# Optimization experiments

Measured on AMD Instinct MI355X. Metric: run time of the kernel, lower is better.

The kernel has to match this reference:

```python
"""One inference step of a 2-layer hybrid streaming encoder trunk (Hymba-style parallel head groups).

Each layer: x += W_out[ retention_group(n) || shortconv_group(n) ] with n = RMSNorm(x), where both
head groups read slices of ONE combined input projection of n; then x += SqReLU-MLP(RMSNorm(x)).
A final RMSNorm is applied. Retention is multi-scale per-head exponential decay (RetNet), computed in
its chunkwise-recurrent form (chunks of CHUNK frames, scan over chunks) with rotary q/k and a
per-head group norm + swish output gate. The short-conv group computes B * conv3(C * h) with a causal
depthwise width-3 convolution.

Inputs:
  x_prompt   (BATCH, SEQ, D_MODEL)            first SEQ frames of BATCH new streams, positions 0..SEQ-1
  x_sample   (DEC_BATCH, DEC_SEQ, D_MODEL)     next frames of running streams, positions PAST_LEN..PAST_LEN+DEC_SEQ-1
  state_ret  (DEPTH, DEC_BATCH, N_RET_HEADS, RET_HEAD_DIM, RET_HEAD_DIM)  retention state after PAST_LEN frames
  state_conv (DEPTH, DEC_BATCH, CONV_K-1, CONV_WIDTH)   last 2 conv-input rows (C*h) of the past
  weights (stacked over DEPTH where per-layer).
Returns tuple:
  (y_prompt         (BATCH, SEQ, D_MODEL),
   y_sample         (DEC_BATCH, DEC_SEQ, D_MODEL),
   new_ret_prompt   (DEPTH, BATCH, N_RET_HEADS, RET_HEAD_DIM, RET_HEAD_DIM),
   new_conv_prompt  (DEPTH, BATCH, CONV_K-1, CONV_WIDTH),
   new_ret_sample   (DEPTH, DEC_BATCH, N_RET_HEADS, RET_HEAD_DIM, RET_HEAD_DIM),
   new_conv_sample  (DEPTH, DEC_BATCH, CONV_K-1, CONV_WIDTH))
"""
import jax, jax.numpy as jnp
from jax import lax

D_MODEL = 1024
BATCH = 8
SEQ = 4096
DEPTH = 2
DEC_BATCH = 16
DEC_SEQ = 16
PAST_LEN = 2048

CHUNK = 64
MIX_WIDTH = D_MODEL
RET_WIDTH = MIX_WIDTH // 2
CONV_WIDTH = MIX_WIDTH - RET_WIDTH
N_RET_HEADS = 4
RET_HEAD_DIM = RET_WIDTH // N_RET_HEADS
CONV_K = 3
D_FF = 4 * D_MODEL
ROPE_BASE = 10000.0
RMS_EPS = 1e-6
GN_EPS = 1e-5
IN_COLS = 4 * RET_WIDTH + 3 * CONV_WIDTH
SPLITS = [RET_WIDTH, 2 * RET_WIDTH, 3 * RET_WIDTH, 4 * RET_WIDTH,
          4 * RET_WIDTH + CONV_WIDTH, 4 * RET_WIDTH + 2 * CONV_WIDTH]


def rms_norm(x, w):
    xf = x.astype(jnp.float32)
    y = xf * lax.rsqrt(jnp.mean(xf * xf, axis=-1, keepdims=True) + RMS_EPS)
    return (y * w.astype(jnp.float32)).astype(x.dtype)


def retention_log_decay():
    return jnp.log(1.0 - jnp.exp2(-5.0 - jnp.arange(N_RET_HEADS, dtype=jnp.float32)))


def rope(x, pos):
    half = RET_HEAD_DIM // 2
    inv = ROPE_BASE ** (-jnp.arange(half, dtype=jnp.float32) / half)
    ang = pos.astype(jnp.float32)[:, None] * inv[None, :]
    cos = jnp.cos(ang)[None, :, None, :]
    sin = jnp.sin(ang)[None, :, None, :]
    x1, x2 = x[..., :half], x[..., half:]
    return jnp.concatenate([x1 * cos - x2 * sin, x1 * sin + x2 * cos], axis=-1)


def retention_chunkwise(q, k, v, r0, chunk):
    """o_n = sum_{m<=n} gamma^(n-m) (q_n . k_m) v_m, via chunkwise recurrence.
    q, k, v (B, L, H, d) float32; r0 (B, H, d, d). Returns o (B, L, H, d), final state."""
    b, l, h, d = q.shape
    nc = l // chunk

    def to_chunks(t):
        return t.reshape(b, nc, chunk, h, d).transpose(1, 0, 3, 2, 4)

    lg = retention_log_decay()
    idx = jnp.arange(chunk, dtype=jnp.float32)
    diff = idx[:, None] - idx[None, :]
    causal = diff >= 0
    dmat = jnp.where(causal[None], jnp.exp(jnp.where(causal, diff, 0.0)[None] * lg[:, None, None]), 0.0)
    q_dec = jnp.exp((idx[None, :] + 1.0) * lg[:, None])
    k_dec = jnp.exp((chunk - 1.0 - idx[None, :]) * lg[:, None])
    chunk_dec = jnp.exp(chunk * lg)

    def step(r, qkv):
        qc, kc, vc = qkv
        s = jnp.einsum('bhnd,bhmd->bhnm', qc, kc) * dmat[None]
        o = (jnp.einsum('bhnm,bhmv->bhnv', s, vc)
             + jnp.einsum('bhnd,bhdv->bhnv', qc * q_dec[None, :, :, None], r))
        r = (r * chunk_dec[None, :, None, None]
             + jnp.einsum('bhmd,bhmv->bhdv', kc * k_dec[None, :, :, None], vc))
        return r, o

    r_final, o = lax.scan(step, r0, (to_chunks(q), to_chunks(k), to_chunks(v)))
    o = o.transpose(1, 0, 3, 2, 4).reshape(b, l, h, d)
    return o, r_final


def hybrid_layer(x, pos, r0, conv_buf, chunk, ln1_w, w_in, conv_w, ret_norm_w, w_out,
                 ln2_w, w_up, w_down):
    b, l, _ = x.shape
    n = rms_norm(x, ln1_w)
    proj = n @ w_in
    q, k, v, g, gate_b, gate_c, hc = jnp.split(proj, SPLITS, axis=-1)

    shp = (b, l, N_RET_HEADS, RET_HEAD_DIM)
    qf = rope(q.reshape(shp).astype(jnp.float32), pos)
    kf = rope(k.reshape(shp).astype(jnp.float32), pos) * (RET_HEAD_DIM ** -0.5)
    vf = v.reshape(shp).astype(jnp.float32)
    o, r_new = retention_chunkwise(qf, kf, vf, r0.astype(jnp.float32), chunk)
    mu = jnp.mean(o, axis=-1, keepdims=True)
    oc = o - mu
    o = oc * lax.rsqrt(jnp.mean(oc * oc, axis=-1, keepdims=True) + GN_EPS)
    o = o.reshape(b, l, RET_WIDTH) * ret_norm_w.astype(jnp.float32)
    ret_out = (jax.nn.silu(g.astype(jnp.float32)) * o).astype(x.dtype)

    u = gate_c * hc
    padded = jnp.concatenate([conv_buf.astype(u.dtype), u], axis=1)
    z = padded[:, 0:l] * conv_w[:, 0]
    for j in range(1, CONV_K):
        z = z + padded[:, j:j + l] * conv_w[:, j]
    conv_out = gate_b * z
    new_buf = padded[:, l:]

    x = x + jnp.concatenate([ret_out, conv_out], axis=-1) @ w_out

    h2 = rms_norm(x, ln2_w)
    x = x + jnp.square(jax.nn.relu(h2 @ w_up)) @ w_down
    return x, r_new, new_buf


def setup_inputs(seed: int = 0) -> dict:
    key = jax.random.key(seed)
    ks = jax.random.split(key, 13)
    f32 = jnp.float32
    nrm = jax.random.normal
    return {
        "x_prompt": nrm(ks[0], (BATCH, SEQ, D_MODEL), f32),
        "x_sample": nrm(ks[1], (DEC_BATCH, DEC_SEQ, D_MODEL), f32),
        "state_ret": 0.1 * nrm(ks[2], (DEPTH, DEC_BATCH, N_RET_HEADS, RET_HEAD_DIM, RET_HEAD_DIM), f32),
        "state_conv": nrm(ks[3], (DEPTH, DEC_BATCH, CONV_K - 1, CONV_WIDTH), f32),
        "ln1_w": 1.0 + 0.02 * nrm(ks[4], (DEPTH, D_MODEL), f32),
        "w_in": nrm(ks[5], (DEPTH, D_MODEL, IN_COLS), f32) * D_MODEL ** -0.5,
        "conv_w": nrm(ks[6], (DEPTH, CONV_WIDTH, CONV_K), f32) * CONV_K ** -0.5,
        "ret_norm_w": 1.0 + 0.02 * nrm(ks[7], (DEPTH, RET_WIDTH), f32),
        "w_out": nrm(ks[8], (DEPTH, MIX_WIDTH, D_MODEL), f32) * MIX_WIDTH ** -0.5,
        "ln2_w": 1.0 + 0.02 * nrm(ks[9], (DEPTH, D_MODEL), f32),
        "w_mlp_up": nrm(ks[10], (DEPTH, D_MODEL, D_FF), f32) * D_MODEL ** -0.5,
        "w_mlp_down": nrm(ks[11], (DEPTH, D_FF, D_MODEL), f32) * D_FF ** -0.5,
        "ln_f_w": 1.0 + 0.02 * nrm(ks[12], (D_MODEL,), f32),
    }


def reference(x_prompt, x_sample, state_ret, state_conv, ln1_w, w_in, conv_w, ret_norm_w,
              w_out, ln2_w, w_mlp_up, w_mlp_down, ln_f_w):
    b_p, l_p, _ = x_prompt.shape
    b_s, l_s, _ = x_sample.shape
    pos_p = jnp.arange(l_p)
    pos_s = PAST_LEN + jnp.arange(l_s)
    chunk_p = min(CHUNK, l_p)
    chunk_s = l_s

    xp, xs = x_prompt, x_sample
    ret_p, conv_p, ret_s, conv_s = [], [], [], []
    for i in range(DEPTH):
        r0_p = jnp.zeros((b_p, N_RET_HEADS, RET_HEAD_DIM, RET_HEAD_DIM), jnp.float32)
        buf0_p = jnp.zeros((b_p, CONV_K - 1, CONV_WIDTH), x_prompt.dtype)
        xp, rp, bp = hybrid_layer(xp, pos_p, r0_p, buf0_p, chunk_p, ln1_w[i], w_in[i], conv_w[i],
                                  ret_norm_w[i], w_out[i], ln2_w[i], w_mlp_up[i], w_mlp_down[i])
        xs, rs, bs = hybrid_layer(xs, pos_s, state_ret[i], state_conv[i], chunk_s, ln1_w[i], w_in[i],
                                  conv_w[i], ret_norm_w[i], w_out[i], ln2_w[i], w_mlp_up[i],
                                  w_mlp_down[i])
        ret_p.append(rp)
        conv_p.append(bp)
        ret_s.append(rs)
        conv_s.append(bs)

    y_prompt = rms_norm(xp, ln_f_w)
    y_sample = rms_norm(xs, ln_f_w)
    new_ret_prompt = jnp.stack(ret_p).astype(state_ret.dtype)
    new_conv_prompt = jnp.stack(conv_p).astype(state_conv.dtype)
    new_ret_sample = jnp.stack(ret_s).astype(state_ret.dtype)
    new_conv_sample = jnp.stack(conv_s).astype(state_conv.dtype)
    return (y_prompt, y_sample, new_ret_prompt, new_conv_prompt, new_ret_sample, new_conv_sample)
```

## Files before the change

### kernel.hip

```cpp
#include <hip/hip_runtime.h>
#include <hip/hip_cooperative_groups.h>
#include <cstdio>
#include <cstdint>
namespace cg = cooperative_groups;
namespace pg8 {
#define PG8_LAS __attribute__((address_space(3)))
typedef unsigned short bf16_t;
typedef short bf16x8 __attribute__((ext_vector_type(8)));
typedef float f32x4 __attribute__((ext_vector_type(4)));
typedef unsigned u32x4 __attribute__((ext_vector_type(4)));
constexpr int BM = 256, BK = 64, HALF = 128, HTB = HALF * BK * 2  , STAGE_BYTES = 8 * HTB, NXCD = 8, WGM = 8;

__host__ __device__ __forceinline__ int lds_byte(int r, int c) { const int st = (r >> 4) * 2 + (c >> 5), rr = r & 15, cc = c & 31, ob = rr * 64 + cc * 2; return st * 1024 + (ob ^ (((ob >> 9) & 1) << 5)); }
__host__ __device__ __forceinline__ void stage_rc(int b, int& R, int& C) { const int st = b / 1024, sb = b % 1024, swz = sb ^ (((sb >> 9) & 1) << 5); R = (st >> 1) * 16 + swz / 64; C = (st & 1) * 32 + (swz % 64) / 2; }
__host__ __device__ __forceinline__ int perm32(int rho) { const int n = rho >> 4, i = rho & 15; return 8 * (i >> 2) + 4 * n + (i & 3); }

struct Unit { int pm, pn, idx; };
struct Gemm { const bf16_t* A; const bf16_t* Bt; int M, N, K, Kloop; };

struct StaticOrder {
    int nM, nN, nwg, G, c;
    __host__ __device__ __forceinline__ void init(int M, int N, int G_, int c_) { nM = M / BM; nN = N / BM; nwg = nM * nN; G = G_; c = c_; }
    __host__ __device__ __forceinline__ void map(int L, int& pm, int& pn) const {
        int wgid = L; { const int q = nwg / NXCD, r = nwg % NXCD, xcd = wgid % NXCD, off = wgid / NXCD; wgid = (xcd < r ? xcd * (q + 1) : r * (q + 1) + (xcd - r) * q) + off; }
        const int nig = WGM * nN, gid = wgid / nig, fm = gid * WGM, gsz = (nM - fm) < WGM ? (nM - fm) : WGM;
        pm = fm + ((wgid % nig) % gsz); pn = (wgid % nig) / gsz;
    }
    __host__ __device__ __forceinline__ bool next(int i, Unit& u) const {
        const long L = (long)i * G + c; if (L >= nwg) return false;
        int wgid = (int)L; { const int q = nwg / NXCD, r = nwg % NXCD, xcd = wgid % NXCD, off = wgid / NXCD; wgid = (xcd < r ? xcd * (q + 1) : r * (q + 1) + (xcd - r) * q) + off; }
        const int nig = WGM * nN, gid = wgid / nig, fm = gid * WGM, gsz = (nM - fm) < WGM ? (nM - fm) : WGM;
        u.pm = fm + ((wgid % nig) % gsz); u.pn = (wgid % nig) / gsz; u.idx = i; return true;
    }
    __device__ __forceinline__ void a_ready(const Unit&) const {}
    __device__ __forceinline__ void done(const Unit&) const {}
};

__device__ __forceinline__ unsigned cvt_pk_bf16(float lo, float hi) { unsigned r; asm volatile("v_cvt_pk_bf16_f32 %0, %1, %2" : "=v"(r) : "v"(lo), "v"(hi)); return r; }
typedef float f32x2 __attribute__((ext_vector_type(2)));

constexpr int DM = 1024, NBATCH = 8, SEQ = 4096, DEPTH = 2, DBATCH = 16, DSEQ = 16, PAST = 2048;
constexpr int MP = NBATCH * SEQ, MS = DBATCH * DSEQ, MT = MP + MS;
constexpr int NIN = 3584, DFF = 4096, LDP = 3072;
constexpr float RMS_EPS = 1e-6f, GN_EPS = 1e-5f;

__device__ __forceinline__ void store8bf(bf16_t* p, const f32x4 a, const f32x4 b) {
    u32x4 w; w.x = cvt_pk_bf16(a[0], a[1]); w.y = cvt_pk_bf16(a[2], a[3]); w.z = cvt_pk_bf16(b[0], b[1]); w.w = cvt_pk_bf16(b[2], b[3]);
    *(u32x4*)p = w;
}
__device__ __forceinline__ float row_rstd(const float* ssp, int r) {
    const f32x4* sp = (const f32x4*)(ssp + (size_t)r * 16);
    const f32x4 s0 = sp[0], s1 = sp[1], s2 = sp[2], s3 = sp[3];
    const f32x4 s = (s0 + s1) + (s2 + s3);
    const float tot = (s[0] + s[1]) + (s[2] + s[3]);
    return __builtin_amdgcn_rsqf(tot * (1.0f / DM) + RMS_EPS);
}
__device__ __forceinline__ float silu_f(float x) { return x * __builtin_amdgcn_rcpf(1.0f + __builtin_amdgcn_exp2f(-1.4426950408889634f * x)); }

struct EpiIn {
    static constexpr bool PERM = true, AFTER_DRAIN = false;
    bf16_t* proj; const PG8_LAS float* rbuf; float* nconv_p; float* nconv_s;
    __device__ __forceinline__ void operator()(f32x4 (&acc)[2][2][4][2], const Unit& u, int wr, int wc, int fr, int fq) const {
        const int pn = u.pn, tcol = wc * 32 + 8 * fq;
        const PG8_LAS float* rb = rbuf + u.idx * BM + wr * 64 + fr;
        if (pn < 4) {
            const int i0 = 32 * (wc & 1) + 8 * fq;
            float ir[8];
#pragma unroll
            for (int e = 0; e < 8; ++e) ir[e] = __builtin_amdgcn_exp2f(-(float)(i0 + e) * (13.287712379549449f / 64.0f)) * 0.15915494309189535f;
            const int dcol = (pn < 2 ? 0 : 512) + 128 * (2 * (pn & 1) + (wc >> 1)) + i0;
#pragma unroll
            for (int ai = 0; ai < 2; ++ai)
#pragma unroll
                for (int m = 0; m < 4; ++m) {
                    const int r = u.pm * BM + ai * HALF + wr * 64 + m * 16 + fr;
                    const float rs = rb[ai * HALF + m * 16];
                    float fp = (float)(r < MP ? (r & (SEQ - 1)) : PAST + (r & (DSEQ - 1)));
                    asm volatile("" : "+v"(fp) :: "memory");
                    f32x4 o1[2], o2[2];
#pragma unroll
                    for (int n = 0; n < 2; ++n)
#pragma unroll
                        for (int e = 0; e < 4; ++e) {
                            const float rev = fp * ir[4 * n + e], f = __builtin_amdgcn_fractf(rev);
                            const float c = __builtin_amdgcn_cosf(f), s = __builtin_amdgcn_sinf(f);
                            const float x1 = acc[ai][0][m][n][e] * rs, x2 = acc[ai][1][m][n][e] * rs;
                            o1[n][e] = x1 * c - x2 * s; o2[n][e] = x1 * s + x2 * c;
                        }
                    bf16_t* prow = proj + (size_t)r * LDP + dcol;
                    store8bf(prow, o1[0], o1[1]); store8bf(prow + 64, o2[0], o2[1]);
                }
        } else {
#pragma unroll
            for (int ai = 0; ai < 2; ++ai)
#pragma unroll
                for (int m = 0; m < 4; ++m) {
                    const int r = u.pm * BM + ai * HALF + wr * 64 + m * 16 + fr;
                    const float rs = rb[ai * HALF + m * 16];
                    const f32x4 a0 = acc[ai][0][m][0] * rs, a1 = acc[ai][0][m][1] * rs, b0 = acc[ai][1][m][0] * rs, b1 = acc[ai][1][m][1] * rs;
                    bf16_t* prow = proj + (size_t)r * LDP;
                    if (pn < 10) {
                        f32x4 x0 = a0, x1 = a1, y0 = b0, y1 = b1;
                        if (pn == 6 || pn == 7) {
#pragma unroll
                            for (int e = 0; e < 4; ++e) { x0[e] = silu_f(x0[e]); x1[e] = silu_f(x1[e]); y0[e] = silu_f(y0[e]); y1[e] = silu_f(y1[e]); }
                        }
                        const int dcol = 256 * pn + tcol;
                        store8bf(prow + dcol, x0, x1); store8bf(prow + dcol + 128, y0, y1);
                    } else {
                        const f32x4 u0 = a0 * b0, u1 = a1 * b1;
                        const int cc = 128 * (pn - 10) + tcol;
                        store8bf(prow + 2560 + cc, u0, u1);
                        if (r < MP) { const int t = r & (SEQ - 1); if (t >= SEQ - 2) { float* d = nconv_p + (size_t)((r >> 12) * 2 + (t - (SEQ - 2))) * 512 + cc; *(f32x4*)d = u0; *(f32x4*)(d + 4) = u1; } }
                        else { const int t = r & (DSEQ - 1); if (t >= DSEQ - 2) { float* d = nconv_s + (size_t)(((r - MP) >> 4) * 2 + (t - (DSEQ - 2))) * 512 + cc; *(f32x4*)d = u0; *(f32x4*)(d + 4) = u1; } }
                    }
                }
        }
    }
};
struct EpiRes {
    static constexpr bool PERM = false, AFTER_DRAIN = false;
    const float* xs_main; const float* xs_tail; float* X; bf16_t* xb; float* ssp;
    __device__ __forceinline__ void operator()(f32x4 (&acc)[2][2][4][2], const Unit& u, int wr, int wc, int fr, int fq) const {
        typedef unsigned u32x2v __attribute__((ext_vector_type(2)));
        const int cb = u.pn * BM + wc * 32 + 4 * fq;
#pragma unroll
        for (int g = 0; g < 4; ++g) {
            const int ai = g >> 1, mb = (g & 1) * 2;
            const int r0 = u.pm * BM + ai * HALF + wr * 64 + mb * 16 + fr;
            const float* xs = (r0 < MP ? xs_main + (size_t)r0 * DM : xs_tail + (size_t)(r0 - MP) * DM) + cb;
            f32x4 xv[2][2][2];
#pragma unroll
            for (int m = 0; m < 2; ++m)
#pragma unroll
                for (int bj = 0; bj < 2; ++bj)
#pragma unroll
                    for (int n = 0; n < 2; ++n) xv[m][bj][n] = *(const f32x4*)(xs + (size_t)m * 16 * DM + bj * HALF + n * 16);
#pragma unroll
            for (int m = 0; m < 2; ++m) {
                const int r = r0 + m * 16;
                float ss = 0.f;
#pragma unroll
                for (int bj = 0; bj < 2; ++bj)
#pragma unroll
                    for (int n = 0; n < 2; ++n) {
                        const int c = cb + bj * HALF + n * 16;
                        const f32x4 v = xv[m][bj][n] + acc[ai][bj][mb + m][n];
                        *(f32x4*)(X + (size_t)r * DM + c) = v;
                        u32x2v w; w.x = cvt_pk_bf16(v[0], v[1]); w.y = cvt_pk_bf16(v[2], v[3]);
                        *(u32x2v*)(xb + (size_t)r * DM + c) = w;
                        ss += (v[0] * v[0] + v[1] * v[1]) + (v[2] * v[2] + v[3] * v[3]);
                    }
                ss += __shfl_xor(ss, 16); ss += __shfl_xor(ss, 32);
                if (fq == 0) ssp[(size_t)r * 16 + 4 * u.pn + wc] = ss;
            }
            asm volatile("" ::: "memory");
        }
    }
};
struct EpiUp {
    static constexpr bool PERM = true, AFTER_DRAIN = false;
    bf16_t* H; const PG8_LAS float* rbuf;
    __device__ __forceinline__ void operator()(f32x4 (&acc)[2][2][4][2], const Unit& u, int wr, int wc, int fr, int fq) const {
        const PG8_LAS float* rb = rbuf + u.idx * BM + wr * 64 + fr;
#pragma unroll
        for (int ai = 0; ai < 2; ++ai)
#pragma unroll
            for (int m = 0; m < 4; ++m) {
                const int r = u.pm * BM + ai * HALF + wr * 64 + m * 16 + fr;
                const float rs = rb[ai * HALF + m * 16];
                bf16_t* hrow = H + (size_t)r * DFF + u.pn * BM + wc * 32 + 8 * fq;
#pragma unroll
                for (int bj = 0; bj < 2; ++bj) {
                    f32x4 v0 = acc[ai][bj][m][0] * rs, v1 = acc[ai][bj][m][1] * rs;
#pragma unroll
                    for (int e = 0; e < 4; ++e) { const float p = fmaxf(v0[e], 0.f), q = fmaxf(v1[e], 0.f); v0[e] = p * p; v1[e] = q * q; }
                    store8bf(hrow + bj * HALF, v0, v1);
                }
            }
    }
};
template <class Sched> __device__ __forceinline__ void rstd_prepass(PG8_LAS float* rbuf, const float* ssp, const Sched& S) {
    int tid = threadIdx.x; asm volatile("" : "+v"(tid));
    const int row = tid >> 1, half = tid & 1;
    Unit u;
    for (int i = 0; S.next(i, u); ++i) {
        const f32x4* sp = (const f32x4*)(ssp + (size_t)(u.pm * BM + row) * 16 + half * 8);
        const f32x4 a = sp[0], b = sp[1];
        float t = ((a[0] + a[1]) + (a[2] + a[3])) + ((b[0] + b[1]) + (b[2] + b[3]));
        t += __shfl_xor(t, 1);
        if (half == 0) rbuf[i * BM + row] = __builtin_amdgcn_rsqf(t * (1.0f / DM) + RMS_EPS);
    }
    __syncthreads();
}
struct SliceOrder {
    int first, nN, c;
    __device__ __forceinline__ bool next(int i, Unit& u) const { const int idx = c - first; u.pm = MP / BM; u.pn = idx; u.idx = 0; return i == 0 && idx >= 0 && idx < nN; }
    __device__ __forceinline__ void a_ready(const Unit&) const {}
    __device__ __forceinline__ void done(const Unit&) const {}
};
__device__ __forceinline__ void ld16_coh(const f32x4* p, f32x4 (&t)[16]) {
    const f32x4 *p0 = p, *p1 = p + 256, *p2 = p + 512, *p3 = p + 768;
    asm volatile(
        "global_load_dwordx4 %0, %16, off sc1\n\tglobal_load_dwordx4 %1, %16, off offset:1024 sc1\n\tglobal_load_dwordx4 %2, %16, off offset:2048 sc1\n\tglobal_load_dwordx4 %3, %16, off offset:3072 sc1\n\t"
        "global_load_dwordx4 %4, %17, off sc1\n\tglobal_load_dwordx4 %5, %17, off offset:1024 sc1\n\tglobal_load_dwordx4 %6, %17, off offset:2048 sc1\n\tglobal_load_dwordx4 %7, %17, off offset:3072 sc1\n\t"
        "global_load_dwordx4 %8, %18, off sc1\n\tglobal_load_dwordx4 %9, %18, off offset:1024 sc1\n\tglobal_load_dwordx4 %10, %18, off offset:2048 sc1\n\tglobal_load_dwordx4 %11, %18, off offset:3072 sc1\n\t"
        "global_load_dwordx4 %12, %19, off sc1\n\tglobal_load_dwordx4 %13, %19, off offset:1024 sc1\n\tglobal_load_dwordx4 %14, %19, off offset:2048 sc1\n\tglobal_load_dwordx4 %15, %19, off offset:3072 sc1\n\t"
        "s_waitcnt vmcnt(0)"
        : "=&v"(t[0]), "=&v"(t[1]), "=&v"(t[2]), "=&v"(t[3]), "=&v"(t[4]), "=&v"(t[5]), "=&v"(t[6]), "=&v"(t[7]),
          "=&v"(t[8]), "=&v"(t[9]), "=&v"(t[10]), "=&v"(t[11]), "=&v"(t[12]), "=&v"(t[13]), "=&v"(t[14]), "=&v"(t[15])
        : "v"(p0), "v"(p1), "v"(p2), "v"(p3) : "memory");
}
template <class E> struct SplitEpi {
    static constexpr bool PERM = E::PERM, AFTER_DRAIN = false;
    E e; float* part; unsigned* cnt; int slice, nsl;
    __device__ __forceinline__ void operator()(f32x4 (&acc)[2][2][4][2], const Unit& u, int wr, int wc, int fr, int fq) const {
        const int wid = wr * 4 + wc, lane = fq * 16 + fr;
        f32x4* base = (f32x4*)part + (size_t)(u.pn * 8 + wid) * 32 * 64 + lane;
        const size_t sstride = (size_t)16 * 8 * 32 * 64;
        f32x4* dst = base + (size_t)slice * sstride;
#pragma unroll
        for (int q = 0; q < 32; ++q) asm volatile("global_store_dwordx4 %0, %1, off sc1\n\ts_nop 2" :: "v"(dst + q * 64), "v"(acc[q >> 4][(q >> 3) & 1][(q >> 1) & 3][q & 1]) : "memory");
        asm volatile("s_waitcnt vmcnt(0)" ::: "memory");
        unsigned old = 0u;
        if (lane == 0) old = __hip_atomic_fetch_add(cnt + u.pn * 8 + wid, 1u, __ATOMIC_RELAXED, __HIP_MEMORY_SCOPE_AGENT);
        old = (unsigned)__builtin_amdgcn_readfirstlane((int)old);
        if (old + 1u == (unsigned)nsl) {
            __builtin_amdgcn_fence(__ATOMIC_ACQUIRE, "agent");
#pragma unroll
            for (int q = 0; q < 32; ++q) acc[q >> 4][(q >> 3) & 1][(q >> 1) & 3][q & 1] = (f32x4){0.f, 0.f, 0.f, 0.f};
#pragma unroll 1
            for (int sl = 0; sl < nsl; ++sl) {
                const f32x4* src = base + (size_t)sl * sstride;
#pragma unroll
                for (int hb = 0; hb < 2; ++hb) {
                    f32x4 t[16]; ld16_coh(src + hb * 16 * 64, t);
#pragma unroll
                    for (int i = 0; i < 16; ++i) { const int q = hb * 16 + i; acc[q >> 4][(q >> 3) & 1][(q >> 1) & 3][q & 1] += t[i]; }
                }
            }
            e(acc, u, wr, wc, fr, fq);
        }
    }
};
template <class Epi, class Sched, bool ALIGN_EPI = false, bool SP2 = false>
__device__ __forceinline__ void gemm_phase(PG8_LAS unsigned char* lds, const Gemm g, const Sched& S, const Epi& E) {
    int tid_o = threadIdx.x; asm volatile("" : "+v"(tid_o));
    const int tid = tid_o, wid = __builtin_amdgcn_readfirstlane(tid >> 6), lane = tid & 63, wr = wid >> 2, wc = wid & 3, fr = lane & 15, fq = lane >> 4;
    const int K = g.K, nt = g.Kloop / BK;
    unsigned voffA[2], voffB[2];
#pragma unroll
    for (int i = 0; i < 2; ++i) { int R, C; stage_rc(tid * 16 + i * 8192, R, C); const int Rb = Epi::PERM ? ((R & ~31) + perm32(R & 31)) : R;
        voffA[i] = (unsigned)(R * K + C) * 2u; voffB[i] = (unsigned)(Rb * K + C) * 2u; }
    const size_t kstep = (size_t)(BK * 2);
    const size_t hstep = (size_t)HALF * K * 2;
    const size_t tstep = 2 * hstep;
    const unsigned ldsw = (unsigned)wid * 1024u;
    const int aoff = lds_byte(wr * 64 + fr, fq * 8), boff = lds_byte(wc * 32 + fr, fq * 8);
#define PG8_SA(b, h) (((b) * 2 + (h)) * HTB)
#define PG8_SB(b, h) ((4 + (b) * 2 + (h)) * HTB)
#define PG8_STAGE(bufoff, gbase, voff) do { _Pragma("unroll") for (int _i = 0; _i < 2; ++_i) \
        __builtin_amdgcn_global_load_lds((const unsigned*)((const char*)(gbase) + (voff)[_i]), (PG8_LAS unsigned*)(lds + (bufoff) + ldsw + _i * 8192), 16, 0, 0); } while (0)
#define PG8_LDA(dst, b, h) do { _Pragma("unroll") for (int m = 0; m < 4; ++m) _Pragma("unroll") for (int k = 0; k < 2; ++k) dst[m][k] = *(const PG8_LAS bf16x8*)(lds + PG8_SA(b, h) + aoff + m * 2048 + k * 1024); } while (0)
#define PG8_LDB(dst, b, h) do { _Pragma("unroll") for (int n = 0; n < 2; ++n) _Pragma("unroll") for (int k = 0; k < 2; ++k) dst[n][k] = *(const PG8_LAS bf16x8*)(lds + PG8_SB(b, h) + boff + n * 2048 + k * 1024); } while (0)
#define PG8_MMA(ai, bj, At, Bt) do { __builtin_amdgcn_s_setprio(1); _Pragma("unroll") for (int m = 0; m < 4; ++m) _Pragma("unroll") for (int n = 0; n < 2; ++n) _Pragma("unroll") for (int k = 0; k < 2; ++k) \
        acc[ai][bj][m][n] = __builtin_amdgcn_mfma_f32_16x16x32_bf16(Bt[n][k], At[m][k], acc[ai][bj][m][n], 0, 0, 0); __builtin_amdgcn_s_setprio(0); } while (0)
#define PG8_WAIT_V(n) asm volatile("s_waitcnt vmcnt(" #n ")" ::: "memory")
#define PG8_WAIT_L(n) asm volatile("s_waitcnt lgkmcnt(" #n ")" ::: "memory")
#define PG8_BAR __builtin_amdgcn_s_barrier()
#define PG8_SCHED __builtin_amdgcn_sched_barrier(0)
    Unit cur, nxt; int ui = 0;
    if (!S.next(0, cur)) return;
    f32x4 acc[2][2][4][2];
#pragma unroll
    for (int a = 0; a < 2; ++a)
#pragma unroll
        for (int b = 0; b < 2; ++b)
#pragma unroll
            for (int m = 0; m < 4; ++m)
#pragma unroll
                for (int n = 0; n < 2; ++n) acc[a][b][m][n] = (f32x4){0.f, 0.f, 0.f, 0.f};
    bf16x8 At[4][2], B0[2][2], B1[2][2];
    const char* cA = (const char*)g.A + (size_t)cur.pm * tstep; const char* cB = (const char*)g.Bt + (size_t)cur.pn * tstep;
    S.a_ready(cur);
    if constexpr (SP2) {
        PG8_STAGE(PG8_SB(0, 0), cB, voffB); PG8_STAGE(PG8_SB(0, 1), cB + hstep, voffB); PG8_STAGE(PG8_SA(0, 0), cA, voffA); PG8_STAGE(PG8_SA(0, 1), cA + hstep, voffA);
        if (wr == 1) PG8_BAR;
        PG8_WAIT_V(2); PG8_BAR;
        PG8_STAGE(PG8_SB(1, 0), cB + kstep, voffB); PG8_STAGE(PG8_SA(1, 0), cA + kstep, voffA); PG8_STAGE(PG8_SB(1, 1), cB + hstep + kstep, voffB);
        PG8_WAIT_V(6); PG8_BAR;
    } else {
        PG8_STAGE(PG8_SB(0, 0), cB, voffB); PG8_STAGE(PG8_SA(0, 0), cA, voffA); PG8_STAGE(PG8_SB(0, 1), cB + hstep, voffB); PG8_STAGE(PG8_SA(0, 1), cA + hstep, voffA);
        if (wr == 1) PG8_BAR;
        PG8_WAIT_V(4); PG8_BAR;
        PG8_STAGE(PG8_SB(1, 0), cB + kstep, voffB); PG8_STAGE(PG8_SA(1, 0), cA + kstep, voffA); PG8_STAGE(PG8_SB(1, 1), cB + hstep + kstep, voffB);
        PG8_WAIT_V(6); PG8_BAR;
    }
    for (;;) {
        const bool has_next = S.next(ui + 1, nxt);
        const char* nA = has_next ? (const char*)g.A + (size_t)nxt.pm * tstep : cA; const char* nB = has_next ? (const char*)g.Bt + (size_t)nxt.pn * tstep : cB;
        for (int t = 0; t < nt; t += 2) {
            const bool last = (t == nt - 2);
            const char* a1 = cA + (size_t)(t + 1) * kstep;
            const char* a2 = last ? nA : cA + (size_t)(t + 2) * kstep; const char* b2 = last ? nB : cB + (size_t)(t + 2) * kstep;
            const char* a3 = a2 + kstep; const char* b3 = b2 + kstep;
            if (last && has_next) S.a_ready(nxt);
            if constexpr (SP2) {
            PG8_LDB(B0, 0, 0); PG8_LDB(B1, 0, 1); PG8_SCHED; PG8_LDA(At, 0, 0); PG8_STAGE(PG8_SA(1, 1), a1 + hstep, voffA);
            PG8_WAIT_V(8); PG8_WAIT_L(0); PG8_BAR; PG8_MMA(0, 0, At, B0); PG8_MMA(0, 1, At, B1); PG8_BAR; PG8_SCHED;
            PG8_LDA(At, 0, 1); PG8_STAGE(PG8_SB(0, 0), b2, voffB); PG8_STAGE(PG8_SB(0, 1), b2 + hstep, voffB); PG8_STAGE(PG8_SA(0, 0), a2, voffA);
            PG8_WAIT_V(8); PG8_WAIT_L(0); PG8_BAR; PG8_MMA(1, 0, At, B0); PG8_MMA(1, 1, At, B1); PG8_BAR; PG8_SCHED;
            PG8_LDB(B0, 1, 0); PG8_LDB(B1, 1, 1); PG8_SCHED; PG8_LDA(At, 1, 0); PG8_STAGE(PG8_SA(0, 1), a2 + hstep, voffA);
            PG8_WAIT_V(8); PG8_WAIT_L(0); PG8_BAR; PG8_MMA(0, 0, At, B0); PG8_MMA(0, 1, At, B1); PG8_BAR; PG8_SCHED;
            PG8_LDA(At, 1, 1); PG8_STAGE(PG8_SB(1, 0), b3, voffB); PG8_STAGE(PG8_SB(1, 1), b3 + hstep, voffB); PG8_STAGE(PG8_SA(1, 0), a3, voffA);
            PG8_WAIT_V(8); PG8_WAIT_L(0); PG8_BAR; PG8_MMA(1, 0, At, B0); PG8_MMA(1, 1, At, B1); PG8_BAR; PG8_SCHED;
            } else {
            PG8_LDB(B0, 0, 0); PG8_SCHED; PG8_LDA(At, 0, 0); PG8_STAGE(PG8_SA(1, 1), a1 + hstep, voffA);
            PG8_WAIT_L(8); PG8_BAR; PG8_WAIT_L(0); PG8_MMA(0, 0, At, B0); PG8_BAR; PG8_SCHED;
            PG8_LDB(B1, 0, 1); PG8_STAGE(PG8_SB(0, 0), b2, voffB);
            PG8_BAR; PG8_WAIT_L(0); PG8_MMA(0, 1, At, B1); PG8_BAR;
            PG8_LDA(At, 0, 1); PG8_STAGE(PG8_SA(0, 0), a2, voffA);
            PG8_BAR; PG8_WAIT_L(0); PG8_MMA(1, 0, At, B0); PG8_BAR; PG8_SCHED;
            PG8_STAGE(PG8_SB(0, 1), b2 + hstep, voffB);
            PG8_WAIT_V(6); PG8_BAR; PG8_MMA(1, 1, At, B1); PG8_BAR;
// ... 349 lines not shown
}

__device__ __forceinline__ void conv_weight(const float* W, int K, int N, bf16_t* Wt, const float* ksc, int mode, int gtid, int nthr) {
    const int nitems = (K / 8) * N;
    for (int it = gtid; it < nitems; it += nthr) {
        const int ko = it / N, np = it - ko * N, k0 = ko * 8;
        int col = np; float cs = 1.f;
        if (mode == 1) {
            const int pn = np >> 8, bj = (np >> 7) & 1, t = np & 127;
            if (pn < 4) { col = (pn < 2 ? 0 : 512) + 128 * (2 * (pn & 1) + (t >> 6)) + 64 * bj + (t & 63); if (pn >= 2) cs = 0.08838834764831845f; }
            else if (pn >= 10) col = (bj ? 3072 : 2560) + 128 * (pn - 10) + t;
        }
        float v[8];
#pragma unroll
        for (int e = 0; e < 8; ++e) v[e] = W[(size_t)(k0 + e) * N + col] * (ksc ? ksc[k0 + e] : 1.f) * cs;
        u32x4 o; o.x = pk2(v[0], v[1]); o.y = pk2(v[2], v[3]); o.z = pk2(v[4], v[5]); o.w = pk2(v[6], v[7]);
        *(u32x4*)(Wt + (size_t)np * K + k0) = o;
    }
}
__device__ __forceinline__ float wave_sum(float v) {
#pragma unroll
    for (int o = 1; o < 64; o <<= 1) v += __shfl_xor(v, o);
    return v;
}

struct Args { const float* in[13]; float* out; unsigned char* ws; };

__global__ void __launch_bounds__(NTHR, 2) hymba_fwd(Args args) {
    extern __shared__ __attribute__((aligned(16))) unsigned char lds_raw[];
    LAS unsigned char* lds = (LAS unsigned char*)lds_raw;
    cg::grid_group grid = cg::this_grid();
    const int tid = threadIdx.x, lane = tid & 63, wave = __builtin_amdgcn_readfirstlane(tid >> 6);
    const int G = gridDim.x, bx = blockIdx.x;
    const int gtid = bx * NTHR + tid, nthr = G * NTHR, gw = bx * 8 + wave, ngw = G * 8;
    unsigned char* ws = args.ws;
    const float* x_prompt = args.in[0]; const float* x_sample = args.in[1]; const float* state_ret = args.in[2]; const float* state_conv = args.in[3];
    const float* ln1_w = args.in[4]; const float* w_in = args.in[5]; const float* conv_w = args.in[6]; const float* ret_norm_w = args.in[7];
    const float* w_out = args.in[8]; const float* ln2_w = args.in[9]; const float* w_up = args.in[10]; const float* w_dn = args.in[11]; const float* ln_f_w = args.in[12];
    float* out = args.out;
    bf16_t* WtIn = (bf16_t*)(ws + WS_WIN); bf16_t* WtOut = (bf16_t*)(ws + WS_WOUT); bf16_t* WtUp = (bf16_t*)(ws + WS_WUP); bf16_t* WtDn = (bf16_t*)(ws + WS_WDN);
    float* ssp = (float*)(ws + WS_SSP); float* sseg = (float*)(ws + WS_SSEG);
    bf16_t* xb = (bf16_t*)(ws + WS_XB); bf16_t* proj = (bf16_t*)(ws + WS_PROJ); bf16_t* mix = (bf16_t*)(ws + WS_MIX); bf16_t* Hb = (bf16_t*)(ws + WS_H);
    unsigned* ctl = (unsigned*)(ws + WS_CTL); float* part = (float*)(ws + WS_PART);
    volatile LAS unsigned* MISC = (volatile LAS unsigned*)(lds + 131072 + 512);
    if (tid < 64) MISC[tid] = 0u;
    if (bx == 0) { for (int i = tid; i < CTL_WORDS; i += NTHR) ctl[i] = 0u; }
    __syncthreads();
    int kslice = 256; asm volatile("" : "+s"(kslice));
    LAS float* rbuf = (LAS float*)(lds + 131072 + 1024);
    float* X = out;

#pragma unroll 1
    for (int l = 0; l < DEPTH; ++l) {
        conv_weight(w_in + (size_t)l * DM * NIN, DM, NIN, WtIn + (size_t)l * NIN * DM, ln1_w + l * DM, 1, gtid, nthr);
        conv_weight(w_out + (size_t)l * DM * DM, DM, DM, WtOut + (size_t)l * DM * DM, nullptr, 0, gtid, nthr);
        conv_weight(w_up + (size_t)l * DM * DFF, DM, DFF, WtUp + (size_t)l * DFF * DM, ln2_w + l * DM, 0, gtid, nthr);
        conv_weight(w_dn + (size_t)l * DFF * DM, DFF, DM, WtDn + (size_t)l * DM * DFF, nullptr, 0, gtid, nthr);
    }
    for (int r = gw; r < MT; r += ngw) {
        const float* xr = r < MP ? x_prompt + (size_t)r * DM : x_sample + (size_t)(r - MP) * DM;
        float s = 0.f;
#pragma unroll
        for (int q = 0; q < 4; ++q) {
            const f32x4 v = *(const f32x4*)(xr + 256 * q + 4 * lane);
            u32x2 p; p.x = pk2(v[0], v[1]); p.y = pk2(v[2], v[3]);
            *(u32x2*)(xb + (size_t)r * DM + 256 * q + 4 * lane) = p;
            s += (v[0] * v[0] + v[1] * v[1]) + (v[2] * v[2] + v[3] * v[3]);
        }
        s = wave_sum(s);
        if (lane < 16) ssp[(size_t)r * 16 + lane] = lane == 0 ? s : 0.f;
    }
    grid.sync();
    XcdBarrier bar = xcd_barrier_post(ctl, MISC + 8);

#pragma unroll 1
    for (int l = 0; l < DEPTH; ++l) {
        {
            const bf16_t* Bw = WtIn + (size_t)l * NIN * DM;
            pg8::EpiIn E{proj, rbuf, out + O_CONVP + (size_t)l * NBATCH * 1024, out + O_CONVS + (size_t)l * DBATCH * 1024};
            { pg8::Gemm g{xb, Bw, MP, NIN, DM, DM}; pg8::StaticOrder S; S.init(MP, NIN, G, bx); pg8::rstd_prepass(rbuf, ssp, S); pg8::gemm_phase<pg8::EpiIn, pg8::StaticOrder, true, true>(lds, g, S, E); }
#pragma unroll 1
            for (int s = 0; s < DM / 256; ++s) {
                pg8::Gemm g{xb + s * 256, Bw + s * 256, MT, NIN, DM, kslice}; pg8::SliceOrder S{s * (NIN / 256), NIN / 256, bx}; pg8::rstd_prepass(rbuf, ssp, S);
                pg8::SplitEpi<pg8::EpiIn> E2{E, part, ctl + CW_CNT + (l * 4 + 0) * 128, s, DM / 256};
                pg8::gemm_phase<pg8::SplitEpi<pg8::EpiIn>, pg8::SliceOrder, false, true>(lds, g, S, E2);
            }
        }
        xcd_barrier(bar);
        for (int k2 = 0; ; ++k2) {
            int it;
            if (G == 256) { if (k2 == 0) it = bx; else if (k2 == 1 && bx >= 224) it = bx + 32; else break; }
            else { it = bx + k2 * G; if (it >= 288) break; }
            if (it < 224) {
                const int b = it / 28, rem = it - b * 28, h = rem / 7, sg = rem - h * 7;
                ret_item(lds, proj, mix, b * SEQ + sg * 512, 8, 64, h, head_lg2(h), false, 0, nullptr, 0, sseg + (size_t)((b * 4 + h) * 8 + sg) * 16384, nullptr);
            } else {
                const int si = it - 224, b = si >> 2, h = si & 3;
                ret_item(lds, proj, mix, MP + b * DSEQ, 1, DSEQ, h, head_lg2(h), true, 2, state_ret + (size_t)((l * DBATCH + b) * 4 + h) * 16384, 0,
                         out + O_RETS + (size_t)((l * DBATCH + b) * 4 + h) * 16384, ret_norm_w + l * 512);
            }
        }
        conv_phase(proj, mix, conv_w + (size_t)l * 512 * 3, state_conv + (size_t)l * DBATCH * 1024, bx, nthr);
        xcd_barrier(bar);
        for (int it = bx; it < 256; it += G) {
            const int b = it >> 5, h = (it >> 3) & 3, sg = it & 7;
            ret_item(lds, proj, mix, b * SEQ + sg * 512, 8, 64, h, head_lg2(h), true, sg > 0 ? 1 : 0, sseg + (size_t)((b * 4 + h) * 8) * 16384, sg,
                     sg == 7 ? out + O_RETP + (size_t)((l * NBATCH + b) * 4 + h) * 16384 : nullptr, ret_norm_w + l * 512);
        }
        xcd_barrier(bar);
        {
            const bf16_t* Bw = WtOut + (size_t)l * DM * DM;
            pg8::EpiRes E{l == 0 ? x_prompt : X, l == 0 ? x_sample : X + (size_t)MP * DM, X, xb, ssp};
            { pg8::Gemm g{mix, Bw, MP, DM, DM, DM}; pg8::StaticOrder S; S.init(MP, DM, G, bx); pg8::gemm_phase<pg8::EpiRes, pg8::StaticOrder, true, true>(lds, g, S, E); }
#pragma unroll 1
            for (int s = 0; s < DM / 256; ++s) {
                pg8::Gemm g{mix + s * 256, Bw + s * 256, MT, DM, DM, kslice}; pg8::SliceOrder S{s * (DM / 256), DM / 256, bx};
                pg8::SplitEpi<pg8::EpiRes> E2{E, part, ctl + CW_CNT + (l * 4 + 1) * 128, s, DM / 256};
                pg8::gemm_phase<pg8::SplitEpi<pg8::EpiRes>, pg8::SliceOrder, false, true>(lds, g, S, E2);
            }
        }
        xcd_barrier(bar);
        {
            const bf16_t* Bw = WtUp + (size_t)l * DFF * DM;
            pg8::EpiUp E{Hb, rbuf};
            { pg8::Gemm g{xb, Bw, MP, DFF, DM, DM}; pg8::StaticOrder S; S.init(MP, DFF, G, bx); pg8::rstd_prepass(rbuf, ssp, S); pg8::gemm_phase<pg8::EpiUp, pg8::StaticOrder, true, true>(lds, g, S, E); }
#pragma unroll 1
            for (int s = 0; s < DM / 256; ++s) {
                pg8::Gemm g{xb + s * 256, Bw + s * 256, MT, DFF, DM, kslice}; pg8::SliceOrder S{s * (DFF / 256), DFF / 256, bx}; pg8::rstd_prepass(rbuf, ssp, S);
                pg8::SplitEpi<pg8::EpiUp> E2{E, part, ctl + CW_CNT + (l * 4 + 2) * 128, s, DM / 256};
                pg8::gemm_phase<pg8::SplitEpi<pg8::EpiUp>, pg8::SliceOrder, false, true>(lds, g, S, E2);
            }
        }
        xcd_barrier(bar);
        {
            const bf16_t* Bw = WtDn + (size_t)l * DM * DFF;
            pg8::EpiRes E{X, X + (size_t)MP * DM, X, xb, ssp};
            { pg8::Gemm g{Hb, Bw, MP, DM, DFF, DFF}; pg8::StaticOrder S; S.init(MP, DM, G, bx); pg8::gemm_phase<pg8::EpiRes, pg8::StaticOrder, true, true>(lds, g, S, E); }
#pragma unroll 1
            for (int s = 0; s < 4; ++s) {
                pg8::Gemm g{Hb + s * 1024, Bw + s * 1024, MT, DM, DFF, 4 * kslice}; pg8::SliceOrder S{s * (DM / 256), DM / 256, bx};
                pg8::SplitEpi<pg8::EpiRes> E2{E, part, ctl + CW_CNT + (l * 4 + 3) * 128, s, 4};
                pg8::gemm_phase<pg8::SplitEpi<pg8::EpiRes>, pg8::SliceOrder, false, true>(lds, g, S, E2);
            }
        }
        xcd_barrier(bar);
    }
    int tid2 = threadIdx.x; asm volatile("" : "+v"(tid2));
    const int lane2 = tid2 & 63, gw2 = bx * 8 + __builtin_amdgcn_readfirstlane(tid2 >> 6);
    for (int r = gw2; r < MT; r += ngw) {
        const float rs = pg8::row_rstd(ssp, r);
        float* xr = X + (size_t)r * DM;
#pragma unroll
        for (int q = 0; q < 4; ++q) {
            const f32x4 v = *(const f32x4*)(xr + 256 * q + 4 * lane2), wv = *(const f32x4*)(ln_f_w + 256 * q + 4 * lane2);
            *(f32x4*)(xr + 256 * q + 4 * lane2) = v * rs * wv;
        }
    }
}

extern "C" void kernel_launch(void* const* d_in, const int* in_sizes, int n_in, void* d_out, int out_size, void* d_ws, size_t ws_size, hipStream_t stream) {
    static int grid = 0;
    if (grid == 0) {
        int dev = 0, cus = 0, per_cu = 0;
        if (n_in != 13 || ws_size < WS_END) { fprintf(stderr, "kernel_launch: unexpected n_in %d / ws_size %zu (need %zu)\n", n_in, ws_size, (size_t)WS_END); grid = -1; return; }
        hipGetDevice(&dev);
        hipDeviceGetAttribute(&cus, hipDeviceAttributeMultiprocessorCount, dev);
        hipFuncSetAttribute((const void*)hymba_fwd, hipFuncAttributeMaxDynamicSharedMemorySize, LDS_BYTES);
        hipOccupancyMaxActiveBlocksPerMultiprocessor(&per_cu, (const void*)hymba_fwd, NTHR, LDS_BYTES);
        if (per_cu < 1) { fprintf(stderr, "kernel_launch: occupancy query says %d blocks/CU\n", per_cu); per_cu = 1; }
        (void)hipGetLastError();
        grid = cus;
    }
    if (grid < 0) return;
    Args a{};
    for (int i = 0; i < 13; ++i) a.in[i] = (const float*)d_in[i];
    a.out = (float*)d_out; a.ws = (unsigned char*)d_ws;
    void* kargs[] = {&a};
    hipError_t e = hipLaunchCooperativeKernel((const void*)hymba_fwd, dim3(grid), dim3(NTHR), kargs, LDS_BYTES, stream);
    if (e != hipSuccess) fprintf(stderr, "cooperative launch failed: %s (grid %d)\n", hipGetErrorString(e), grid);
}
```

Measured before the change: 2.485 ms.

## Distribute split-K reduction across all slice workgroups with spin-wait on counter

Split-K reductions for the small tail GEMM previously had the last-arriving workgroup sum all partials and run the whole epilogue. Now every slice workgroup waits on the counter with a timeout, then reduces and runs the epilogue for its own subset of row groups, selected by a new gmask argument on each epilogue. The down-projection split goes from 4 to 8 slices so the per-workgroup share stays balanced. This spreads the serialized reduction tail across workgroups, in exchange for spin-waiting that needs all slices co-resident, plus a timeout flag.

```diff
diff --git a/kernel.hip b/kernel.hip
--- a/kernel.hip
+++ b/kernel.hip
@@ -60,7 +60,7 @@
 struct EpiIn {
     static constexpr bool PERM = true, AFTER_DRAIN = false;
     bf16_t* proj; const PG8_LAS float* rbuf; float* nconv_p; float* nconv_s;
-    __device__ __forceinline__ void operator()(f32x4 (&acc)[2][2][4][2], const Unit& u, int wr, int wc, int fr, int fq) const {
+    __device__ __forceinline__ void operator()(f32x4 (&acc)[2][2][4][2], const Unit& u, int wr, int wc, int fr, int fq, unsigned gmask = 0xffu) const {
         const int pn = u.pn, tcol = wc * 32 + 8 * fq;
         const PG8_LAS float* rb = rbuf + u.idx * BM + wr * 64 + fr;
         if (pn < 4) {
@@ -73,6 +73,7 @@
             for (int ai = 0; ai < 2; ++ai)
 #pragma unroll
                 for (int m = 0; m < 4; ++m) {
+                    if (!((gmask >> (ai * 4 + m)) & 1u)) continue;
                     const int r = u.pm * BM + ai * HALF + wr * 64 + m * 16 + fr;
                     const float rs = rb[ai * HALF + m * 16];
                     float fp = (float)(r < MP ? (r & (SEQ - 1)) : PAST + (r & (DSEQ - 1)));
@@ -95,6 +96,7 @@
             for (int ai = 0; ai < 2; ++ai)
 #pragma unroll
                 for (int m = 0; m < 4; ++m) {
+                    if (!((gmask >> (ai * 4 + m)) & 1u)) continue;
                     const int r = u.pm * BM + ai * HALF + wr * 64 + m * 16 + fr;
                     const float rs = rb[ai * HALF + m * 16];
                     const f32x4 a0 = acc[ai][0][m][0] * rs, a1 = acc[ai][0][m][1] * rs, b0 = acc[ai][1][m][0] * rs, b1 = acc[ai][1][m][1] * rs;
@@ -121,11 +123,12 @@
 struct EpiRes {
     static constexpr bool PERM = false, AFTER_DRAIN = false;
     const float* xs_main; const float* xs_tail; float* X; bf16_t* xb; float* ssp;
-    __device__ __forceinline__ void operator()(f32x4 (&acc)[2][2][4][2], const Unit& u, int wr, int wc, int fr, int fq) const {
+    __device__ __forceinline__ void operator()(f32x4 (&acc)[2][2][4][2], const Unit& u, int wr, int wc, int fr, int fq, unsigned gmask = 0xffu) const {
         typedef unsigned u32x2v __attribute__((ext_vector_type(2)));
         const int cb = u.pn * BM + wc * 32 + 4 * fq;
 #pragma unroll
         for (int g = 0; g < 4; ++g) {
+            if (!((gmask >> (2 * g)) & 3u)) continue;
             const int ai = g >> 1, mb = (g & 1) * 2;
             const int r0 = u.pm * BM + ai * HALF + wr * 64 + mb * 16 + fr;
             const float* xs = (r0 < MP ? xs_main + (size_t)r0 * DM : xs_tail + (size_t)(r0 - MP) * DM) + cb;
@@ -138,6 +141,7 @@
                     for (int n = 0; n < 2; ++n) xv[m][bj][n] = *(const f32x4*)(xs + (size_t)m * 16 * DM + bj * HALF + n * 16);
 #pragma unroll
             for (int m = 0; m < 2; ++m) {
+                if (!((gmask >> (2 * g + m)) & 1u)) continue;
                 const int r = r0 + m * 16;
                 float ss = 0.f;
 #pragma unroll
@@ -161,12 +165,13 @@
 struct EpiUp {
     static constexpr bool PERM = true, AFTER_DRAIN = false;
     bf16_t* H; const PG8_LAS float* rbuf;
-    __device__ __forceinline__ void operator()(f32x4 (&acc)[2][2][4][2], const Unit& u, int wr, int wc, int fr, int fq) const {
+    __device__ __forceinline__ void operator()(f32x4 (&acc)[2][2][4][2], const Unit& u, int wr, int wc, int fr, int fq, unsigned gmask = 0xffu) const {
         const PG8_LAS float* rb = rbuf + u.idx * BM + wr * 64 + fr;
 #pragma unroll
         for (int ai = 0; ai < 2; ++ai)
 #pragma unroll
             for (int m = 0; m < 4; ++m) {
+                if (!((gmask >> (ai * 4 + m)) & 1u)) continue;
                 const int r = u.pm * BM + ai * HALF + wr * 64 + m * 16 + fr;
                 const float rs = rb[ai * HALF + m * 16];
                 bf16_t* hrow = H + (size_t)r * DFF + u.pn * BM + wc * 32 + 8 * fq;
@@ -199,22 +204,11 @@
     __device__ __forceinline__ void a_ready(const Unit&) const {}
     __device__ __forceinline__ void done(const Unit&) const {}
 };
-__device__ __forceinline__ void ld16_coh(const f32x4* p, f32x4 (&t)[16]) {
-    const f32x4 *p0 = p, *p1 = p + 256, *p2 = p + 512, *p3 = p + 768;
-    asm volatile(
-        "global_load_dwordx4 %0, %16, off sc1\n\tglobal_load_dwordx4 %1, %16, off offset:1024 sc1\n\tglobal_load_dwordx4 %2, %16, off offset:2048 sc1\n\tglobal_load_dwordx4 %3, %16, off offset:3072 sc1\n\t"
-        "global_load_dwordx4 %4, %17, off sc1\n\tglobal_load_dwordx4 %5, %17, off offset:1024 sc1\n\tglobal_load_dwordx4 %6, %17, off offset:2048 sc1\n\tglobal_load_dwordx4 %7, %17, off offset:3072 sc1\n\t"
-        "global_load_dwordx4 %8, %18, off sc1\n\tglobal_load_dwordx4 %9, %18, off offset:1024 sc1\n\tglobal_load_dwordx4 %10, %18, off offset:2048 sc1\n\tglobal_load_dwordx4 %11, %18, off offset:3072 sc1\n\t"
-        "global_load_dwordx4 %12, %19, off sc1\n\tglobal_load_dwordx4 %13, %19, off offset:1024 sc1\n\tglobal_load_dwordx4 %14, %19, off offset:2048 sc1\n\tglobal_load_dwordx4 %15, %19, off offset:3072 sc1\n\t"
-        "s_waitcnt vmcnt(0)"
-        : "=&v"(t[0]), "=&v"(t[1]), "=&v"(t[2]), "=&v"(t[3]), "=&v"(t[4]), "=&v"(t[5]), "=&v"(t[6]), "=&v"(t[7]),
-          "=&v"(t[8]), "=&v"(t[9]), "=&v"(t[10]), "=&v"(t[11]), "=&v"(t[12]), "=&v"(t[13]), "=&v"(t[14]), "=&v"(t[15])
-        : "v"(p0), "v"(p1), "v"(p2), "v"(p3) : "memory");
-}
-template <class E> struct SplitEpi {
+template <class E, int NSL> struct SplitEpi {
     static constexpr bool PERM = E::PERM, AFTER_DRAIN = false;
-    E e; float* part; unsigned* cnt; int slice, nsl;
+    E e; float* part; unsigned* cnt; unsigned* tmo; int slice;
     __device__ __forceinline__ void operator()(f32x4 (&acc)[2][2][4][2], const Unit& u, int wr, int wc, int fr, int fq) const {
+        constexpr int NG = 8 / NSL;
         const int wid = wr * 4 + wc, lane = fq * 16 + fr;
         f32x4* base = (f32x4*)part + (size_t)(u.pn * 8 + wid) * 32 * 64 + lane;
         const size_t sstride = (size_t)16 * 8 * 32 * 64;
@@ -222,24 +216,50 @@
 #pragma unroll
         for (int q = 0; q < 32; ++q) asm volatile("global_store_dwordx4 %0, %1, off sc1\n\ts_nop 2" :: "v"(dst + q * 64), "v"(acc[q >> 4][(q >> 3) & 1][(q >> 1) & 3][q & 1]) : "memory");
         asm volatile("s_waitcnt vmcnt(0)" ::: "memory");
-        unsigned old = 0u;
-        if (lane == 0) old = __hip_atomic_fetch_add(cnt + u.pn * 8 + wid, 1u, __ATOMIC_RELAXED, __HIP_MEMORY_SCOPE_AGENT);
-        old = (unsigned)__builtin_amdgcn_readfirstlane((int)old);
-        if (old + 1u == (unsigned)nsl) {
-            __builtin_amdgcn_fence(__ATOMIC_ACQUIRE, "agent");
-#pragma unroll
-            for (int q = 0; q < 32; ++q) acc[q >> 4][(q >> 3) & 1][(q >> 1) & 3][q & 1] = (f32x4){0.f, 0.f, 0.f, 0.f};
-#pragma unroll 1
-            for (int sl = 0; sl < nsl; ++sl) {
-                const f32x4* src = base + (size_t)sl * sstride;
-#pragma unroll
-                for (int hb = 0; hb < 2; ++hb) {
-                    f32x4 t[16]; ld16_coh(src + hb * 16 * 64, t);
-#pragma unroll
-                    for (int i = 0; i < 16; ++i) { const int q = hb * 16 + i; acc[q >> 4][(q >> 3) & 1][(q >> 1) & 3][q & 1] += t[i]; }
-                }
-            }
-            e(acc, u, wr, wc, fr, fq);
+        unsigned* cw = cnt + u.pn * 8 + wid;
+        if (lane == 0) __hip_atomic_fetch_add(cw, 1u, __ATOMIC_RELAXED, __HIP_MEMORY_SCOPE_AGENT);
+        { unsigned sp = 0u;
+          while ((unsigned)__builtin_amdgcn_readfirstlane((int)__hip_atomic_load(cw, __ATOMIC_RELAXED, __HIP_MEMORY_SCOPE_AGENT)) < (unsigned)NSL) {
+              __builtin_amdgcn_s_sleep(1);
+              if (++sp > (1u << 20)) { if (lane == 0) __hip_atomic_store(tmo, 1u, __ATOMIC_RELAXED, __HIP_MEMORY_SCOPE_AGENT); break; }
+          } }
+        __builtin_amdgcn_fence(__ATOMIC_ACQUIRE, "agent");
+#pragma unroll
+        for (int s = 0; s < NSL; ++s) {
+            if (slice != s) continue;
+            f32x4 sum[NG][4];
+#pragma unroll
+            for (int gi = 0; gi < NG; ++gi)
+#pragma unroll
+                for (int p = 0; p < 4; ++p) sum[gi][p] = (f32x4){0.f, 0.f, 0.f, 0.f};
+#pragma unroll
+            for (int sb = 0; sb < NSL; sb += 4) {
+                f32x4 t[4][NG][4];
+#pragma unroll
+                for (int sl = sb; sl < sb + 4; ++sl)
+#pragma unroll
+                    for (int gi = 0; gi < NG; ++gi)
+#pragma unroll
+                        for (int p = 0; p < 4; ++p) {
+                            const int g = s * NG + gi, ai = g >> 2, m = g & 3, bj = p >> 1, n = p & 1, q = ((ai * 2 + bj) * 4 + m) * 2 + n;
+                            if (sl != s) t[sl - sb][gi][p] = base[(size_t)sl * sstride + q * 64];
+                        }
+#pragma unroll
+                for (int sl = sb; sl < sb + 4; ++sl)
+#pragma unroll
+                    for (int gi = 0; gi < NG; ++gi)
+#pragma unroll
+                        for (int p = 0; p < 4; ++p) {
+                            const int g = s * NG + gi, ai = g >> 2, m = g & 3, bj = p >> 1, n = p & 1;
+                            sum[gi][p] += (sl == s) ? acc[ai][bj][m][n] : t[sl - sb][gi][p];
+                        }
+                asm volatile("" ::: "memory");
+            }
+#pragma unroll
+            for (int gi = 0; gi < NG; ++gi)
+#pragma unroll
+                for (int p = 0; p < 4; ++p) { const int g = s * NG + gi; acc[g >> 2][p >> 1][g & 3][p & 1] = sum[gi][p]; }
+            e(acc, u, wr, wc, fr, fq, ((1u << NG) - 1u) << (s * NG));
         }
     }
 };
@@ -755,8 +775,8 @@
 #pragma unroll 1
             for (int s = 0; s < DM / 256; ++s) {
                 pg8::Gemm g{xb + s * 256, Bw + s * 256, MT, NIN, DM, kslice}; pg8::SliceOrder S{s * (NIN / 256), NIN / 256, bx}; pg8::rstd_prepass(rbuf, ssp, S);
-                pg8::SplitEpi<pg8::EpiIn> E2{E, part, ctl + CW_CNT + (l * 4 + 0) * 128, s, DM / 256};
-                pg8::gemm_phase<pg8::SplitEpi<pg8::EpiIn>, pg8::SliceOrder, false, true>(lds, g, S, E2);
+                pg8::SplitEpi<pg8::EpiIn, 4> E2{E, part, ctl + CW_CNT + (l * 4 + 0) * 128, ctl + 16, s};
+                pg8::gemm_phase<pg8::SplitEpi<pg8::EpiIn, 4>, pg8::SliceOrder, false, true>(lds, g, S, E2);
             }
         }
         xcd_barrier(bar);
@@ -788,8 +808,8 @@
 #pragma unroll 1
             for (int s = 0; s < DM / 256; ++s) {
                 pg8::Gemm g{mix + s * 256, Bw + s * 256, MT, DM, DM, kslice}; pg8::SliceOrder S{s * (DM / 256), DM / 256, bx};
-                pg8::SplitEpi<pg8::EpiRes> E2{E, part, ctl + CW_CNT + (l * 4 + 1) * 128, s, DM / 256};
-                pg8::gemm_phase<pg8::SplitEpi<pg8::EpiRes>, pg8::SliceOrder, false, true>(lds, g, S, E2);
+                pg8::SplitEpi<pg8::EpiRes, 4> E2{E, part, ctl + CW_CNT + (l * 4 + 1) * 128, ctl + 16, s};
+                pg8::gemm_phase<pg8::SplitEpi<pg8::EpiRes, 4>, pg8::SliceOrder, false, true>(lds, g, S, E2);
             }
         }
         xcd_barrier(bar);
@@ -800,8 +820,8 @@
 #pragma unroll 1
             for (int s = 0; s < DM / 256; ++s) {
                 pg8::Gemm g{xb + s * 256, Bw + s * 256, MT, DFF, DM, kslice}; pg8::SliceOrder S{s * (DFF / 256), DFF / 256, bx}; pg8::rstd_prepass(rbuf, ssp, S);
-                pg8::SplitEpi<pg8::EpiUp> E2{E, part, ctl + CW_CNT + (l * 4 + 2) * 128, s, DM / 256};
-                pg8::gemm_phase<pg8::SplitEpi<pg8::EpiUp>, pg8::SliceOrder, false, true>(lds, g, S, E2);
+                pg8::SplitEpi<pg8::EpiUp, 4> E2{E, part, ctl + CW_CNT + (l * 4 + 2) * 128, ctl + 16, s};
+                pg8::gemm_phase<pg8::SplitEpi<pg8::EpiUp, 4>, pg8::SliceOrder, false, true>(lds, g, S, E2);
             }
         }
         xcd_barrier(bar);
@@ -810,10 +830,10 @@
             pg8::EpiRes E{X, X + (size_t)MP * DM, X, xb, ssp};
             { pg8::Gemm g{Hb, Bw, MP, DM, DFF, DFF}; pg8::StaticOrder S; S.init(MP, DM, G, bx); pg8::gemm_phase<pg8::EpiRes, pg8::StaticOrder, true, true>(lds, g, S, E); }
 #pragma unroll 1
-            for (int s = 0; s < 4; ++s) {
-                pg8::Gemm g{Hb + s * 1024, Bw + s * 1024, MT, DM, DFF, 4 * kslice}; pg8::SliceOrder S{s * (DM / 256), DM / 256, bx};
-                pg8::SplitEpi<pg8::EpiRes> E2{E, part, ctl + CW_CNT + (l * 4 + 3) * 128, s, 4};
-                pg8::gemm_phase<pg8::SplitEpi<pg8::EpiRes>, pg8::SliceOrder, false, true>(lds, g, S, E2);
+            for (int s = 0; s < 8; ++s) {
+                pg8::Gemm g{Hb + s * 512, Bw + s * 512, MT, DM, DFF, 2 * kslice}; pg8::SliceOrder S{s * (DM / 256), DM / 256, bx};
+                pg8::SplitEpi<pg8::EpiRes, 8> E2{E, part, ctl + CW_CNT + (l * 4 + 3) * 128, ctl + 16, s};
+                pg8::gemm_phase<pg8::SplitEpi<pg8::EpiRes, 8>, pg8::SliceOrder, false, true>(lds, g, S, E2);
             }
         }
         xcd_barrier(bar);
```

Result: faster. 2.364 ms (-4.9%).
